# Kernel tuning notes

Hardware: AMD Instinct MI355X
Metric: run time of the kernel (lower is better)

Reference implementation:

```python
import jax
import jax.numpy as jnp
from jax import lax
import numpy as np


D_MODEL = 1024
BATCH = 4
SEQ = 4096
DEPTH = 2

HEAD_DIM = 64
GROUP_HEADS = 4
GROUP_WIDTH = GROUP_HEADS * HEAD_DIM
N_GROUPS = 4
D_MIX = N_GROUPS * GROUP_WIDTH
ROPE_THETA = 500000.0
EPS = 1e-6
Q_BLOCK = 128
N_MEM = 256
XA_HEADS = 4
XA_WIDTH = XA_HEADS * HEAD_DIM
HG_CHUNK = 64
DSA_LATENT = 128
IDX_HEADS = 8
IDX_DIM = 32
DSA_TOPK_MAX = 256
CMP_BLOCK = 32
CMP_STRIDE = 16
CMP_HIDDEN = 256
SLC_BLOCK = 64
SLC_TOPN = 16
WINDOW = 512
ML_CHUNK = 64
CONV_WIDTH = 4
D_FF = -(-8 * D_MODEL // (3 * 256)) * 256

HG_SPLITS = (GROUP_WIDTH,) * 4
DSA_SPLITS = (GROUP_WIDTH, DSA_LATENT, IDX_HEADS * IDX_DIM, IDX_DIM, IDX_HEADS)
NSA_SPLITS = (GROUP_WIDTH,) + (HEAD_DIM,) * 6 + (3 * GROUP_HEADS,)
ML_SPLITS = (2 * GROUP_WIDTH, GROUP_WIDTH, GROUP_WIDTH, GROUP_HEADS, GROUP_HEADS)
GROUP_COLS = (sum(HG_SPLITS), sum(DSA_SPLITS), sum(NSA_SPLITS), sum(ML_SPLITS))
IN_COLS = sum(GROUP_COLS)


F32 = jnp.float32


def split_cols(t, sizes):
    return jnp.split(t, [int(s) for s in np.cumsum(sizes)[:-1]], axis=-1)


def split_heads(t, n):
    return t.reshape(t.shape[:-1] + (n, t.shape[-1] // n))


def rms_norm(t, g):
    t32 = t.astype(F32)
    y = t32 * lax.rsqrt(jnp.mean(t32 * t32, axis=-1, keepdims=True) + EPS)
    return (y * g.astype(F32)).astype(t.dtype)


def partial_rope(t, pos):
    d = t.shape[-1]
    rd = d // 4
    half = rd // 2
    inv = ROPE_THETA ** (-jnp.arange(half, dtype=F32) * 2.0 / rd)
    ang = pos.astype(F32)[:, None] * inv[None, :]
    cos = jnp.cos(ang)[:, None, :].astype(t.dtype)
    sin = jnp.sin(ang)[:, None, :].astype(t.dtype)
    x1, x2 = t[..., :half], t[..., half:rd]
    return jnp.concatenate([x1 * cos - x2 * sin, x2 * cos + x1 * sin, t[..., rd:]], axis=-1)


def masked_softmax(s, mask):
    s = jnp.where(mask, s.astype(F32), -jnp.inf)
    m = jnp.max(s, axis=-1, keepdims=True)
    m = jnp.where(jnp.isfinite(m), m, 0.0)
    e = jnp.exp(s - m)
    den = jnp.sum(e, axis=-1, keepdims=True)
    return e / jnp.where(den > 0, den, 1.0)


def gather_rows(table, idx):
    return jax.vmap(lambda tb, ix: tb[ix])(table, idx)


def causal_conv(t, w, b):
    y = lax.conv_general_dilated(t, w[:, None, :].astype(t.dtype), window_strides=(1,),
                                 padding=[(CONV_WIDTH - 1, 0)],
                                 dimension_numbers=('NWC', 'WIO', 'NWC'),
                                 feature_group_count=t.shape[-1])
    return y + b.astype(t.dtype)


def to_chunks(t, c):
    b_, l_, h_ = t.shape[:3]
    t = t.reshape((b_, l_ // c, c, h_) + t.shape[3:])
    return jnp.moveaxis(t, (1, 3), (0, 2))


def from_chunks(t):
    t = jnp.moveaxis(t, (0, 2), (1, 3))
    return t.reshape((t.shape[0], t.shape[1] * t.shape[2], t.shape[3]) + t.shape[4:])


def unblock(o):
    o = jnp.moveaxis(o, 0, 1)
    return o.reshape((o.shape[0], o.shape[1] * o.shape[2]) + o.shape[3:])


def hgrn2_mixer(cols, lb, o_gain):
    b_, l_ = cols.shape[:2]
    q, f, i, g = split_cols(cols, HG_SPLITS)
    q = split_heads(jax.nn.silu(q), GROUP_HEADS).astype(F32) * HEAD_DIM ** -0.5
    forget = lb + (1.0 - lb) * jax.nn.sigmoid(f.astype(F32))
    k = split_heads(1.0 - forget, GROUP_HEADS)
    logf = split_heads(jnp.log(forget), GROUP_HEADS)
    v = split_heads(i, GROUP_HEADS).astype(F32)
    tri = jnp.tril(jnp.ones((HG_CHUNK, HG_CHUNK), bool))[:, :, None]

    def step(state, inp):
        qc, kc, vc, gc = inp
        bcum = jnp.cumsum(gc, axis=2)
        o_inter = jnp.einsum('bhtk,bhkv->bhtv', qc * jnp.exp(bcum), state)
        diff = bcum[:, :, :, None, :] - bcum[:, :, None, :, :]
        decay = jnp.exp(jnp.where(tri, diff, -jnp.inf))
        attn = jnp.einsum('bhtk,bhsk,bhtsk->bhts', qc, kc, decay)
        out = o_inter + jnp.einsum('bhts,bhsv->bhtv', attn, vc)
        b_last = bcum[:, :, -1:, :]
        state = (jnp.exp(b_last[:, :, 0, :])[..., None] * state
                 + jnp.einsum('bhsk,bhsv->bhkv', kc * jnp.exp(b_last - bcum), vc))
        return state, out

    s0 = jnp.zeros((b_, GROUP_HEADS, HEAD_DIM, HEAD_DIM), F32)
    xs = (to_chunks(q, HG_CHUNK), to_chunks(k, HG_CHUNK), to_chunks(v, HG_CHUNK), to_chunks(logf, HG_CHUNK))
    _, o = lax.scan(step, s0, xs)
    o = rms_norm(from_chunks(o), o_gain).astype(cols.dtype)
    o = o * jax.nn.silu(split_heads(g, GROUP_HEADS))
    return o.reshape(b_, l_, GROUP_WIDTH)


def dsa_mixer(cols, pos, kv_gain, w_uk, w_uv, q_gain, k_gain, idxk_gain):
    b_, l_ = cols.shape[:2]
    q, ckv, iq, ik, iw = split_cols(cols, DSA_SPLITS)
    q = partial_rope(rms_norm(split_heads(q, GROUP_HEADS), q_gain), pos)
    ckv = rms_norm(ckv, kv_gain)
    k = partial_rope(rms_norm(ckv @ w_uk, k_gain)[:, :, None, :], pos)[:, :, 0]
    v = ckv @ w_uv
    iq = partial_rope(split_heads(iq, IDX_HEADS), pos)
    ik = partial_rope(rms_norm(ik, idxk_gain)[:, :, None, :], pos)[:, :, 0]
    iw = iw * (IDX_HEADS ** -0.5 * IDX_DIM ** -0.5)
    topk = min(DSA_TOPK_MAX, l_ // 4)
    key_pos = jnp.arange(l_)

    def block(bi):
        t0 = bi * Q_BLOCK
        qpos = t0 + jnp.arange(Q_BLOCK)
        qb = lax.dynamic_slice_in_dim(q, t0, Q_BLOCK, axis=1)
        iqb = lax.dynamic_slice_in_dim(iq, t0, Q_BLOCK, axis=1)
        iwb = lax.dynamic_slice_in_dim(iw, t0, Q_BLOCK, axis=1)
        rel = jax.nn.relu(jnp.einsum('bthd,bsd->bhts', iqb, ik))
        score = jnp.einsum('bhts,bth->bts', rel, iwb).astype(F32)
        causal = key_pos[None, :] <= qpos[:, None]
        score = jnp.where(causal[None], score, -jnp.inf)
        _, idx = lax.top_k(score, topk)
        k_sel = gather_rows(k, idx)
        v_sel = gather_rows(v, idx)
        s = jnp.einsum('bthd,btkd->bhtk', qb, k_sel) * HEAD_DIM ** -0.5
        p = masked_softmax(s, (idx <= qpos[None, :, None])[:, None]).astype(v.dtype)
        return jnp.einsum('bhtk,btkd->bthd', p, v_sel)

    o = unblock(lax.map(block, jnp.arange(l_ // Q_BLOCK)))
    return o.reshape(b_, l_, GROUP_WIDTH)


def nsa_mixer(cols, pos, pos_k, pos_v, k_w1, k_w2, v_w1, v_w2, q_gain, k_gains):
    b_, l_ = cols.shape[:2]
    scale = HEAD_DIM ** -0.5
    q, kc, vc, ks, vs, kw, vw, gates = split_cols(cols, NSA_SPLITS)
    q = rms_norm(split_heads(q, GROUP_HEADS), q_gain)
    q_rot = partial_rope(q, pos)
    gates = jax.nn.sigmoid(gates.reshape(b_, l_, 3, GROUP_HEADS, 1))

    n_cmp = (l_ - CMP_BLOCK) // CMP_STRIDE + 1
    cmp_idx = np.arange(n_cmp)[:, None] * CMP_STRIDE + np.arange(CMP_BLOCK)[None, :]

    def compress(t, pe, w1, w2):
        blk = (t[:, cmp_idx] + pe).reshape(b_, n_cmp, CMP_BLOCK * HEAD_DIM)
        return jax.nn.relu(blk @ w1) @ w2

    k_cmp = rms_norm(compress(kc, pos_k, k_w1, k_w2), k_gains[0])
    v_cmp = compress(vc, pos_v, v_w1, v_w2)
    cmp_vis = cmp_idx[:, -1][None, :] <= np.arange(l_)[:, None]
    p_cmp = masked_softmax(jnp.einsum('bthd,bjd->bhtj', q, k_cmp) * scale, cmp_vis)
    o_cmp = jnp.einsum('bhtj,bjd->bthd', p_cmp.astype(v_cmp.dtype), v_cmp)

    n_slc = l_ // SLC_BLOCK
    n_sel = min(SLC_TOPN, n_slc)
    st_c = np.arange(n_cmp) * CMP_STRIDE
    st_s = np.arange(n_slc) * SLC_BLOCK
    overlap = ((st_c[:, None] < st_s[None, :] + SLC_BLOCK)
               & (st_c[:, None] + CMP_BLOCK > st_s[None, :])).astype(np.float32)
    imp = jnp.einsum('bhtj,jn->btn', p_cmp, overlap)
    cur = np.arange(l_)[:, None] // SLC_BLOCK
    blk_id = np.arange(n_slc)[None, :]
    forced = (blk_id == 0) | (blk_id == cur) | (blk_id == cur - 1)
    imp = jnp.where(forced, jnp.inf, jnp.where(blk_id > cur, -jnp.inf, imp))
    _, sel = lax.top_k(imp, n_sel)

    k_s = partial_rope(rms_norm(ks, k_gains[1])[:, :, None], pos)[:, :, 0]
    k_blocks = k_s.reshape(b_, n_slc, SLC_BLOCK, HEAD_DIM)
    v_blocks = vs.reshape(b_, n_slc, SLC_BLOCK, HEAD_DIM)
    k_w = partial_rope(rms_norm(kw, k_gains[2])[:, :, None], pos)[:, :, 0]
    k_pad = jnp.pad(k_w, ((0, 0), (WINDOW, 0), (0, 0)))
    v_pad = jnp.pad(vw, ((0, 0), (WINDOW, 0), (0, 0)))

    def block(bi):
        t0 = bi * Q_BLOCK
        qpos = t0 + jnp.arange(Q_BLOCK)
        qb = lax.dynamic_slice_in_dim(q_rot, t0, Q_BLOCK, axis=1)
        sb = lax.dynamic_slice_in_dim(sel, t0, Q_BLOCK, axis=1)
        kb = gather_rows(k_blocks, sb)
        vb = gather_rows(v_blocks, sb)
        kpos = sb[..., None] * SLC_BLOCK + jnp.arange(SLC_BLOCK)
        s = jnp.einsum('bthd,btnsd->bhtns', qb, kb) * scale
        valid = (kpos <= qpos[None, :, None, None])[:, None]
        p = masked_softmax(s.reshape(b_, GROUP_HEADS, Q_BLOCK, n_sel * SLC_BLOCK),
                           valid.reshape(b_, 1, Q_BLOCK, n_sel * SLC_BLOCK))
        p = p.reshape(b_, GROUP_HEADS, Q_BLOCK, n_sel, SLC_BLOCK).astype(vb.dtype)
        o_slc = jnp.einsum('bhtns,btnsd->bthd', p, vb)
        kwb = lax.dynamic_slice_in_dim(k_pad, t0, WINDOW + Q_BLOCK, axis=1)
        vwb = lax.dynamic_slice_in_dim(v_pad, t0, WINDOW + Q_BLOCK, axis=1)
        wpos = t0 - WINDOW + jnp.arange(WINDOW + Q_BLOCK)
        dist = qpos[:, None] - wpos[None, :]
        wvalid = (dist >= 0) & (dist < WINDOW) & (wpos[None, :] >= 0)
        sw = jnp.einsum('bthd,bsd->bhts', qb, kwb) * scale
        pw = masked_softmax(sw, wvalid[None, None]).astype(vwb.dtype)
        o_swa = jnp.einsum('bhts,bsd->bthd', pw, vwb)
        return o_slc, o_swa

    o_slc, o_swa = lax.map(block, jnp.arange(l_ // Q_BLOCK))
    o = gates[:, :, 0] * o_cmp + gates[:, :, 1] * unblock(o_slc) + gates[:, :, 2] * unblock(o_swa)
    return o.reshape(b_, l_, GROUP_WIDTH)


def mlstm_mixer(cols, conv_w, conv_b, i_bias, f_bias, o_gain):
    b_, l_ = cols.shape[:2]
    qk, v, og, ig, fg = split_cols(cols, ML_SPLITS)
# ... rest of the reference not shown
```

## Files before the change

### kernel.hip

```cpp
#include <hip/hip_runtime.h>
#include <hip/hip_bf16.h>
#include <hip/hip_cooperative_groups.h>
#include <cstdio>
namespace cg = cooperative_groups;

#define DI __device__ __forceinline__
typedef unsigned short u16;
typedef unsigned long long u64;
typedef __attribute__((ext_vector_type(8))) short bf16x8;
typedef __attribute__((ext_vector_type(4))) short s16x4;
typedef __attribute__((ext_vector_type(16))) float f32x16;
typedef __attribute__((ext_vector_type(2))) float f32x2;
typedef __attribute__((ext_vector_type(4))) unsigned u32x4;
typedef __attribute__((ext_vector_type(2))) __bf16 bf16x2v;

constexpr int T_TOK = 16384, SEQL = 4096, NBATCH = 4, DM = 1024;
constexpr int NC = 3456;
constexpr int C_HGQ = 0, C_HGF = 256, C_HGI = 512, C_HGG = 768;
constexpr int C_DQ = 1024, C_CKV = 1280, C_IQ = 1408;
constexpr int C_NQ = 1664, C_KC = 1920, C_VC = 1984, C_KS = 2048, C_VS = 2112, C_KW = 2176, C_VW = 2240;
constexpr int C_MQ = 2304, C_MK = 2560, C_MV = 2816, C_MOG = 3072;
constexpr int C_IK = 3328, C_IW = 3360, C_GATES = 3368, C_IG = 3380, C_FG = 3384;
constexpr int IN_COLS = 3388, DFF = 2816;

// ... 14 lines not shown
constexpr size_t OFF_ROPE64 = 4096 + 16384;
constexpr size_t OFF_ROPE32 = OFF_ROPE64 + 4096 * 8 * 8;
constexpr size_t OFF_BIAS1 = OFF_ROPE32 + 4096 * 4 * 8;
constexpr size_t OFF_WB = al256(OFF_BIAS1 + 4096);
constexpr size_t OFF_COLS = al256(OFF_WB + 2 * W_LAYER * 2);
constexpr size_t OFF_H = al256(OFF_COLS + (size_t)T_TOK * NC * 2);
constexpr size_t OFF_HGST = al256(OFF_H + (size_t)T_TOK * 1024 * 2);
constexpr size_t OFF_MLST = al256(OFF_HGST + (size_t)1024 * 4096 * 4);
constexpr size_t OFF_HGD = al256(OFF_MLST + (size_t)1024 * 4096 * 4);
constexpr size_t OFF_MLN = al256(OFF_HGD + 1024 * 64 * 4);
constexpr size_t OFF_MLSC = al256(OFF_MLN + 1024 * 64 * 4);
constexpr size_t OFF_DK = al256(OFF_MLSC + 3 * 1024 * 4);
constexpr size_t OFF_DVT = al256(OFF_DK + (size_t)T_TOK * 64 * 2);
constexpr size_t OFF_VST = al256(OFF_DVT + (size_t)T_TOK * 64 * 2);
constexpr size_t OFF_VWT = al256(OFF_VST + (size_t)T_TOK * 64 * 2);
constexpr size_t OFF_KCMP = al256(OFF_VWT + (size_t)T_TOK * 64 * 2);
constexpr size_t OFF_VCMPT = al256(OFF_KCMP + 4 * 256 * 64 * 2);
constexpr size_t OFF_HID = al256(OFF_VCMPT + 4 * 256 * 64 * 2);
constexpr size_t OFF_MEMH = al256(OFF_HID + 1024 * 512 * 2);
constexpr size_t OFF_MEMKV = al256(OFF_MEMH + 2 * 1024 * 1024 * 2);
constexpr size_t OFF_MEMVT = al256(OFF_MEMKV + 2 * 1024 * 512 * 2);
constexpr size_t OFF_IKC = al256(OFF_MEMVT + 2 * 4 * 256 * 256 * 2);
constexpr size_t OFF_WUKV = al256(OFF_IKC + (size_t)T_TOK * 32 * 2);
constexpr size_t OFF_END = al256(OFF_WUKV + 2 * 128 * 128 * 2);
static_assert(OFF_END <= (size_t)256 * 1024 * 1024, "workspace overflow");
constexpr size_t OFF_XQ = OFF_HGST;
constexpr size_t OFF_XO = OFF_MLST;
constexpr size_t OFF_G = OFF_COLS;

constexpr int SMEM_BYTES = 75776;
constexpr int NPHASE = 28;
#define DBG_SKIP 0
#define DBG_REP -2
#define DBG_SUB 15
#define DBG_ATT_REP 1
#define DBG_EPI_REP 1
#define DBG_SELREP 1
#define DBG_SLC_REP 1
#define DBG_SWA_REP 1
#define DBG_MK0 0
#define DBG_MK1 16

struct Params {
  const float* x; const float* mem; const float* lb_param; const float* norm_mix; const float* w_in; const float* w_out;
  const float* hg_o_gain; const float* dsa_kv_gain; const float* dsa_w_uk; const float* dsa_w_uv; const float* dsa_q_gain;
  const float* dsa_k_gain; const float* dsa_idxk_gain; const float* nsa_pos_k; const float* nsa_pos_v; const float* nsa_k_w1;
  const float* nsa_k_w2; const float* nsa_v_w1; const float* nsa_v_w2; const float* nsa_q_gain; const float* nsa_k_gains;
// ... 51 lines not shown
    const float sn[4] = {c01.y, c01.w, c23.y, c23.w};
    const bool rot = lg < 2 * LPH;
    const bool isx2 = lg >= LPH;
#pragma unroll
    for (int i = 0; i < 4; ++i) {
      float rv = isx2 ? (x[i] * cs[i] + xp[i] * sn[i]) : (x[i] * cs[i] - xp[i] * sn[i]);
      x[i] = rot ? rv : x[i];
    }
  }
}

DI int map_in(int n) {
  if (n < 1664) return n;
  if (n < 2304) return n + 40;
  if (n < 3328) return n + 52;
  if (n < 3360) return 1664 + (n - 3328);
  if (n < 3368) return 1696 + (n - 3360);
  if (n < 3380) return 2344 + (n - 3368);
  if (n < 3388) return n;
  return -1;
}
DI int map_w13(int n) { int blk = n >> 6, w = n & 63; return w < 32 ? blk * 32 + w : 2816 + blk * 32 + (w - 32); }

DI void job_convert(const float* src, int K, int Nsrc, u16* dst, int mode, int tile_n, int tile_k, float* sm) {
  const int tid = otid(), tx = tid & 15, ty = tid >> 4;
  int n = tile_n * 64 + tx * 4;
  int sn = mode == 0 ? n : (mode == 1 ? map_in(n) : map_w13(n));
  float4 v[4];
#pragma unroll
  for (int i = 0; i < 4; ++i) {
    int kl = ty + 16 * i;
    v[i] = sn >= 0 ? *(const float4*)(src + (size_t)(tile_k * 64 + kl) * Nsrc + sn) : make_float4(0.f, 0.f, 0.f, 0.f);
  }
#pragma unroll
  for (int i = 0; i < 4; ++i) {
    int kl = ty + 16 * i;
    sm[kl * 65 + tx * 4 + 0] = v[i].x; sm[kl * 65 + tx * 4 + 1] = v[i].y; sm[kl * 65 + tx * 4 + 2] = v[i].z; sm[kl * 65 + tx * 4 + 3] = v[i].w;
  }
  __syncthreads();
  int row = tid >> 2, seg = tid & 3;
  unsigned pk[8];
#pragma unroll
  for (int i = 0; i < 8; ++i) pk[i] = pack2(sm[(seg * 16 + 2 * i) * 65 + row], sm[(seg * 16 + 2 * i + 1) * 65 + row]);
  uint4* d = (uint4*)(dst + (size_t)(tile_n * 64 + row) * K + tile_k * 64 + seg * 16);
  d[0] = make_uint4(pk[0], pk[1], pk[2], pk[3]);
  d[1] = make_uint4(pk[4], pk[5], pk[6], pk[7]);
}

DI void job_rmsnorm(const float* X, const float* gain, u16* H, float* copy_out, int row0) {
  const int tid = otid(), lane = tid & 63, w = tid >> 6;
  for (int i = 0; i < 4; ++i) {
    int row = row0 + w * 4 + i;
    const float4* xr = (const float4*)(X + (size_t)row * 1024);
    float4 v[4];
    float ss = 0.f;
#pragma unroll
    for (int j = 0; j < 4; ++j) { v[j] = xr[lane + 64 * j]; ss += v[j].x * v[j].x + v[j].y * v[j].y + v[j].z * v[j].z + v[j].w * v[j].w; }
    ss = wave_sum(ss);
    float rstd = rsqrtf(ss * (1.f / 1024.f) + 1e-6f);
#pragma unroll
    for (int j = 0; j < 4; ++j) {
      float4 g = ((const float4*)gain)[lane + 64 * j];
      uint2 o; o.x = pack2(v[j].x * rstd * g.x, v[j].y * rstd * g.y); o.y = pack2(v[j].z * rstd * g.z, v[j].w * rstd * g.w);
      *(uint2*)(H + (size_t)row * 1024 + (lane + 64 * j) * 4) = o;
      if (copy_out) ((float4*)(copy_out + (size_t)row * 1024))[lane + 64 * j] = v[j];
    }
  }
}

template <int EPI, int AMODE>
DI void gemm_tile(const u16* __restrict__ A, int lda, const u16* __restrict__ Bt, int K, int tm, int tn, char* smem,
                  void* Cp, int ldc, const float* bias, int coff, int kt0 = 0, int kt1 = -1) {
  u16* As = (u16*)smem;
  u16* Bs = As + 2 * 128 * 72;
  const int tid = otid(), lane = tid & 63, w = tid >> 6;
  const int r = lane & 31, h = lane >> 5, wm = w >> 1, wn = w & 1;
  const int lrow = tid >> 3, lseg = tid & 7;
  const u16* ap[4];
  const u16* bp[4];
#pragma unroll
  for (int i = 0; i < 4; ++i) {
    int row = tm * 128 + lrow + 32 * i;
    if (AMODE == 0) ap[i] = A + (size_t)row * lda + lseg * 8;
    else { int m = row < 1019 ? row : 1019; int b = m / 255, j = m % 255; ap[i] = A + ((size_t)(b * 4096 + 16 * j)) * NC + coff + lseg * 8; }
    bp[i] = Bt + (size_t)(tn * 128 + lrow + 32 * i) * K + lseg * 8;
  }
  const size_t akstep = AMODE == 0 ? 64 : NC;
  f32x16 acc[2][2];
#pragma unroll
  for (int a = 0; a < 2; ++a)
#pragma unroll
    for (int b = 0; b < 2; ++b) acc[a][b] = zero16();
  u32x4 ra[4], rb[4];
#pragma unroll
  for (int i = 0; i < 4; ++i) { ra[i] = *(const u32x4*)(ap[i] + (size_t)kt0 * akstep); rb[i] = *(const u32x4*)(bp[i] + (size_t)kt0 * 64); }
#pragma unroll
  for (int i = 0; i < 4; ++i) {
    *(u32x4*)(As + (lrow + 32 * i) * 72 + lseg * 8) = ra[i];
    *(u32x4*)(Bs + (lrow + 32 * i) * 72 + lseg * 8) = rb[i];
  }
  __syncthreads();
  const int nk = kt1 < 0 ? K / 64 : kt1;
  for (int kt = kt0; kt < nk; ++kt) {
    const int cur = (kt - kt0) & 1;
    if (kt + 1 < nk) {
#pragma unroll
      for (int i = 0; i < 4; ++i) { ra[i] = *(const u32x4*)(ap[i] + (size_t)(kt + 1) * akstep); rb[i] = *(const u32x4*)(bp[i] + (size_t)(kt + 1) * 64); }
    }
    const u16* Ac = As + cur * 128 * 72;
    const u16* Bc = Bs + cur * 128 * 72;
#pragma unroll
    for (int s = 0; s < 4; ++s) {
      bf16x8 af[2], bfr[2];
#pragma unroll
      for (int mt = 0; mt < 2; ++mt) af[mt] = *(const bf16x8*)(Ac + (wm * 64 + mt * 32 + r) * 72 + s * 16 + h * 8);
#pragma unroll
      for (int nt = 0; nt < 2; ++nt) bfr[nt] = *(const bf16x8*)(Bc + (wn * 64 + nt * 32 + r) * 72 + s * 16 + h * 8);
#pragma unroll
      for (int mt = 0; mt < 2; ++mt)
#pragma unroll
        for (int nt = 0; nt < 2; ++nt) acc[mt][nt] = MFMA_BF(af[mt], bfr[nt], acc[mt][nt]);
    }
    if (kt + 1 < nk) {
      u16* An = As + (cur ^ 1) * 128 * 72;
      u16* Bn = Bs + (cur ^ 1) * 128 * 72;
#pragma unroll
      for (int i = 0; i < 4; ++i) {
        *(u32x4*)(An + (lrow + 32 * i) * 72 + lseg * 8) = ra[i];
        *(u32x4*)(Bn + (lrow + 32 * i) * 72 + lseg * 8) = rb[i];
      }
    }
    __syncthreads();
  }
  for (int erep = 0; erep < ((EPI == 0 || EPI == 2) ? DBG_EPI_REP : 1); ++erep)
#pragma unroll
  for (int mt = 0; mt < 2; ++mt) {
#pragma unroll
    for (int reg = 0; reg < 16; ++reg) {
      int row = tm * 128 + wm * 64 + mt * 32 + crow(reg, h);
      if (EPI == 0) {
        u16* C = (u16*)Cp;
#pragma unroll
        for (int nt = 0; nt < 2; ++nt) C[(size_t)row * ldc + tn * 128 + wn * 64 + nt * 32 + r] = f2bf(acc[mt][nt][reg]);
      } else if (EPI == 1) {
        float* C = (float*)Cp;
#pragma unroll
        for (int nt = 0; nt < 2; ++nt) { float* q = C + (size_t)row * ldc + tn * 128 + wn * 64 + nt * 32 + r; *q = *q + acc[mt][nt][reg]; }
      } else if (EPI == 2) {
        u16* C = (u16*)Cp;
        float a = acc[mt][0][reg], b = acc[mt][1][reg];
        C[(size_t)row * ldc + (tn * 2 + wn) * 32 + r] = f2bf(siluf_(a) * b);
      } else {
        u16* C = (u16*)Cp;
        if (row < 1020) {
#pragma unroll
          for (int nt = 0; nt < 2; ++nt) {
// ... 144 lines not shown
  if (kt < ntile) { const u16* kp = ikc + (size_t)(kt * 32 + r) * 32 + h * 8; n0 = *(const bf16x8*)kp; n1 = *(const bf16x8*)(kp + 16); }
  for (; kt < ntile; kt += 4) {
    bf16x8 kf0 = n0, kf1 = n1;
    if (kt + 4 < ntile) { const u16* kp = ikc + (size_t)((kt + 4) * 32 + r) * 32 + h * 8; n0 = *(const bf16x8*)kp; n1 = *(const bf16x8*)(kp + 16); }
    f32x16 sc;
    dsa_scores(sc, kf0, kf1, h, iqrow, wq);
#pragma unroll
    for (int reg = 0; reg < 16; ++reg) {
      const int sidx = kt * 32 + crow(reg, h);
      const unsigned ok = okey_of(sc[reg]);
      bool sel = sidx <= tq;
      unsigned digit;
      if (MODE == 0) { digit = ok >> 24; }
      else if (MODE == 1) { sel = sel && ((ok >> shm) == mhi); digit = (ok >> shd) & 255u; }
      else { const unsigned ri = 4095u - (unsigned)sidx; sel = sel && (ok == mhi) && (last_idx ? ((ri >> 4) == mlo) : true); digit = last_idx ? (ri & 15u) : (ri >> 4); }
      const int addr = sel ? (r * 257 + (int)digit) : (32 * 257 + lane);
      atomicAdd(&hist[addr], 1u);
    }
  }
}

constexpr int DSA_CAP = 64;

DI void job_dsa(const Params& p, int layer, int b, int tt, char* smem) {
  const int tid = otid(), lane = tid & 63, w = tid >> 6, r = lane & 31, h = lane >> 5;
  const int t0 = tt * 32, ntile = tt + 1;
  u16* cols = (u16*)(PWS + OFF_COLS);
  const u16* cb = cols + (size_t)b * SEQL * NC;
  const u16* ikc = (const u16*)(PWS + OFF_IKC) + (size_t)b * SEQL * 32;
  unsigned* hist = (unsigned*)smem;
  unsigned* candk = (unsigned*)smem;
  unsigned* candi = (unsigned*)(smem + 8192);
  unsigned* candn = (unsigned*)(smem + 16384);
  u16* Qs = (u16*)smem;
  u16* kvs = (u16*)(smem + 18432);
  unsigned* maskw = (unsigned*)(smem + 37888);
  unsigned* segs = (unsigned*)(smem + 54272);
  unsigned* prehi = (unsigned*)(smem + 55296);
  unsigned* prelo = (unsigned*)(smem + 55424);
  unsigned* need = (unsigned*)(smem + 55552);
  int* flags = (int*)(smem + 55680);
  const float2* rope64 = (const float2*)(PWS + OFF_ROPE64);

  const u16* qrow = cb + (size_t)(t0 + r) * NC;
  u16* iqs = (u16*)(smem + 55808);
  for (int i = 0; i < 4; ++i) {
    int c = tid + 256 * i; int row = c >> 5, seg = c & 31;
    *(u32x4*)(iqs + row * 296 + seg * 8) = *(const u32x4*)(cb + (size_t)(t0 + row) * NC + C_IQ + seg * 8);
  }
  const u16* iqrow = iqs + r * 296;
  float wq[8];
  { float a[4], c[4]; load4bf(qrow + C_IW, a); load4bf(qrow + C_IW + 4, c);
#pragma unroll
    for (int i = 0; i < 4; ++i) { wq[i] = 0.5f * a[i]; wq[4 + i] = 0.5f * c[i]; } }

  if (tid < 32) { prehi[tid] = 0; prelo[tid] = 0; int nd = t0 + tid + 1; need[tid] = nd < 256 ? nd : 256; }
  if (tid < 16) flags[tid] = 0;
  __syncthreads();
  {
    int row = tid >> 3, lg = tid & 7;
    const u16* wr = cb + (size_t)(t0 + row) * NC + C_IW;
    float acc4[4] = {0.f, 0.f, 0.f, 0.f};
#pragma unroll
    for (int hh = 0; hh < 8; ++hh) {
      float wv = 0.5f * bf2f(wr[hh]);
      float x[4]; load4bf(iqs + row * 296 + hh * 32 + lg * 4, x);
// ... 84 lines not shown
    unsigned thi = prehi[r], tlo = prelo[r];
    if (lastpass < 3) thi <<= (24 - 8 * lastpass);
    if (lastpass < 4) tlo = 0; else if (lastpass == 4) tlo <<= 4;
    int kt = w;
    bf16x8 n0, n1;
    if (kt < ntile) { const u16* kp = ikc + (size_t)(kt * 32 + r) * 32 + h * 8; n0 = *(const bf16x8*)kp; n1 = *(const bf16x8*)(kp + 16); }
    for (; kt < ntile; kt += 4) {
      bf16x8 kf0 = n0, kf1 = n1;
      if (kt + 4 < ntile) { const u16* kp = ikc + (size_t)((kt + 4) * 32 + r) * 32 + h * 8; n0 = *(const bf16x8*)kp; n1 = *(const bf16x8*)(kp + 16); }
      f32x16 sc;
      dsa_scores(sc, kf0, kf1, h, iqrow, wq);
      unsigned word = 0;
#pragma unroll
      for (int reg = 0; reg < 16; ++reg) {
        const int sidx = kt * 32 + crow(reg, h);
        const unsigned ok = okey_of(sc[reg]);
        const unsigned ri = 4095u - (unsigned)sidx;
        bool sel = (sidx <= tq) && (ok > thi || (ok == thi && ri >= tlo));
        word |= sel ? (1u << crow(reg, h)) : 0u;
      }
      word |= __shfl_xor(word, 32);
      if (h == 0) maskw[kt * 32 + r] = word;
    }
  }
  __syncthreads();
  {
    const int tokbase = b * SEQL + t0;
    auto src = [&](int slot, int rr) { return cols + (size_t)(tokbase + rr) * NC + C_DQ + slot * 64; };
    auto posf = [&](int slot, int rr) { return t0 + rr; };
    stage_q(Qs, src, posf, p.dsa_q_gain + layer * 64, true, true, rope64, 0.125f * 1.44269504f);
  }
  __syncthreads();
  bf16x8 qf[4];
  load_qfrags(qf, Qs, w, r, h);
  AttnAcc acc; attn_init(acc);
  const u16* Kb = (const u16*)(PWS + OFF_DK) + (size_t)b * SEQL * 64;
  const u16* Vtb = (const u16*)(PWS + OFF_DVT) + (size_t)b * 64 * SEQL;
  for (int rep = 0; rep < DBG_ATT_REP; ++rep) { attn_init(acc);
  attn_run(acc, qf, Kb, 64, SEQL - 1, Vtb, SEQL, ntile, [&](int i) { return i; }, [&](int kt) { return maskw[kt * 32 + r]; }, kvs); }
  float lt = acc.l + __shfl_xor(acc.l, 32);
  float inv = lt > 0.f ? 1.f / lt : 0.f;
  u16* mixed = (u16*)(PWS + OFF_H);
  u16* orow = mixed + (size_t)(b * SEQL + t0 + r) * 1024 + 256 + w * 64;
#pragma unroll
  for (int g = 0; g < 4; ++g) {
    float x0[4], x1[4];
// ... 101 lines not shown
  if (tid == 0) {
    unsigned lo = 0, hi = 0;
    for (int i = 0; i < 32; ++i) { lo |= selm[2 * i]; hi |= selm[2 * i + 1]; }
    int cnt = 0;
    for (int n = 0; n < 64; ++n) {
      bool on = n < 32 ? ((lo >> n) & 1u) : ((hi >> (n - 32)) & 1u);
      if (on) { if (2 * n <= tt) tlist[cnt++] = 2 * n; if (2 * n + 1 <= tt) tlist[cnt++] = 2 * n + 1; }
    }
    nlist[0] = cnt;
  }
  const u16* grow = cb + (size_t)t * NC + C_GATES;
  float g0 = sigmoidf_(bf2f(grow[w])), g1 = sigmoidf_(bf2f(grow[4 + w])), g2 = sigmoidf_(bf2f(grow[8 + w]));
  f32x16 out0, out1;
#pragma unroll
  for (int reg = 0; reg < 16; ++reg) { out0[reg] = g0 * inv_c * ac.o0[reg]; out1[reg] = g0 * inv_c * ac.o1[reg]; }
  __syncthreads();
  stage_q(Qs, src, posf, p.nsa_q_gain + layer * 64, true, true, rope64, qscale);
  __syncthreads();
  load_qfrags(qf, Qs, w, r, h);
  const unsigned mylo = selm[2 * r], myhi = selm[2 * r + 1];
  const int nsl = nlist[0];
  {
    AttnAcc as; attn_init(as);
    const u16* Kb = cb + C_KS;
    const u16* Vtb = (const u16*)(PWS + OFF_VST) + (size_t)b * 64 * SEQL;
    for (int rep = 0; rep < DBG_SLC_REP; ++rep) { attn_init(as);
    attn_run(as, qf, Kb, NC, SEQL - 1, Vtb, SEQL, nsl, [&](int i) { return tlist[i]; },
             [&](int kt) { int n = kt >> 1; bool sel = n < 32 ? ((mylo >> n) & 1u) : ((myhi >> (n - 32)) & 1u); return sel ? lowmask(t - kt * 32 + 1) : 0u; }, kvs); }
    float l2 = as.l + __shfl_xor(as.l, 32);
    float inv = l2 > 0.f ? 1.f / l2 : 0.f;
#pragma unroll
    for (int reg = 0; reg < 16; ++reg) { out0[reg] += g1 * inv * as.o0[reg]; out1[reg] += g1 * inv * as.o1[reg]; }
  }
  {
    AttnAcc aw; attn_init(aw);
    const u16* Kb = cb + C_KW;
    const u16* Vtb = (const u16*)(PWS + OFF_VWT) + (size_t)b * 64 * SEQL;
    const int klo = tt - 16 > 0 ? tt - 16 : 0;
    for (int rep = 0; rep < DBG_SWA_REP; ++rep) { attn_init(aw);
    attn_run(aw, qf, Kb, NC, SEQL - 1, Vtb, SEQL, tt - klo + 1, [&](int i) { return klo + i; },
             [&](int kt) { int lo = t - 511 - kt * 32; unsigned lm = lo <= 0 ? 0xffffffffu : (lo >= 32 ? 0u : (0xffffffffu << lo)); return lowmask(t - kt * 32 + 1) & lm; }, kvs); }
    float l2 = aw.l + __shfl_xor(aw.l, 32);
    float inv = l2 > 0.f ? 1.f / l2 : 0.f;
#pragma unroll
    for (int reg = 0; reg < 16; ++reg) { out0[reg] += g2 * inv * aw.o0[reg]; out1[reg] += g2 * inv * aw.o1[reg]; }
  }
  u16* mixed = (u16*)(PWS + OFF_H);
  u16* orow = mixed + (size_t)(b * SEQL + t) * 1024 + 512 + w * 64;
#pragma unroll
  for (int g = 0; g < 4; ++g) {
    float x0[4], x1[4];
#pragma unroll
    for (int i = 0; i < 4; ++i) { x0[i] = out0[4 * g + i]; x1[i] = out1[4 * g + i]; }
    store4bf(orow + 8 * g + 4 * h, x0);
    store4bf(orow + 32 + 8 * g + 4 * h, x1);
  }
}

DI void job_xattn(const Params& p, int layer, int b, int hd, int tq, char* smem) {
  const int tid = otid(), lane = tid & 63, w = tid >> 6, r = lane & 31, h = lane >> 5;
  u16* Qs = (u16*)smem;
  u16* kvs = (u16*)(smem + 18432);
  const u16* xq = (const u16*)(PWS + OFF_XQ);
// ... 18 lines not shown
#pragma unroll
    for (int i = 0; i < 4; ++i) { x0[i] = a.o0[4 * g + i] * inv; x1[i] = a.o1[4 * g + i] * inv; }
    store4bf(orow + 8 * g + 4 * h, x0);
    store4bf(orow + 32 + 8 * g + 4 * h, x1);
  }
}

DI void job_prep(const Params& p, int layer, int job, char* smem) {
  const int tid = otid();
  const int tok0 = job * 32;
  const int b = tok0 >> 12, pos0 = tok0 & 4095;
  u16* cols = (u16*)(PWS + OFF_COLS);
  const float2* rope64 = (const float2*)(PWS + OFF_ROPE64);
  const float2* rope32 = (const float2*)(PWS + OFF_ROPE32);
  float* ckvn = (float*)smem;
  float* kpre = ckvn + 32 * 128;
  float* vbuf = kpre + 32 * 64;
  for (int it = 0; it < 4; ++it) {
    int row = it * 16 + (tid >> 4), lg = tid & 15;
    int tk = row >> 1, which = row & 1;
    u16* ptr = cols + (size_t)(tok0 + tk) * NC + (which ? C_KW : C_KS) + lg * 4;
    float x[4]; load4bf(ptr, x);
    rowop<64>(x, lg, p.nsa_k_gains + layer * 192 + (which ? 128 : 64), true, true, pos0 + tk, rope64);
    store4bf(ptr, x);
  }
  for (int it = 0; it < 8; ++it) {
    int row = it * 32 + (tid >> 3), lg = tid & 7;
    int tk = row >> 3, hh = row & 7;
    u16* ptr = cols + (size_t)(tok0 + tk) * NC + C_IQ + hh * 32 + lg * 4;
    float x[4]; load4bf(ptr, x);
    rowop<32>(x, lg, nullptr, false, true, pos0 + tk, rope32);
    store4bf(ptr, x);
  }
  {
    int tk = tid >> 3, lg = tid & 7;
    u16* ptr = cols + (size_t)(tok0 + tk) * NC + C_IK + lg * 4;
    float x[4]; load4bf(ptr, x);
    rowop<32>(x, lg, p.dsa_idxk_gain + layer * 32, true, true, pos0 + tk, rope32);
    store4bf((u16*)(PWS + OFF_IKC) + (size_t)(tok0 + tk) * 32 + lg * 4, x);
  }
  u16* ckvb = (u16*)smem;
  for (int it = 0; it < 4; ++it) {
    int tk = it * 8 + (tid >> 5), lg = tid & 31;
    float x[4]; load4bf(cols + (size_t)(tok0 + tk) * NC + C_CKV + lg * 4, x);
    rowop<128>(x, lg, p.dsa_kv_gain + layer * 128, true, false, 0, rope64);
    store4bf(ckvb + tk * 136 + lg * 4, x);
  }
// ... 591 lines not shown
  __shared__ __attribute__((aligned(16))) char smem[SMEM_BYTES];
  int* s_job = (int*)(smem + SMEM_BYTES - 16);
  volatile LAS unsigned* xst = (volatile LAS unsigned*)(smem + SMEM_BYTES - 32);
  if (otid() == 0) { xst[0] = 0u; xst[1] = 0u; }
  __syncthreads();
  XcdBarrier xb = xcd_barrier_post((unsigned*)(p.ws + OFF_BAR), xst);
  int* ctr0 = (int*)(PWS + OFF_CTR);
  u16* WB = (u16*)(PWS + OFF_WB);
  u16* cols = (u16*)(PWS + OFF_COLS);
  u16* Hb = (u16*)(PWS + OFF_H);
  const int tid = otid();

  for (int ph2 = 0; ph2 < 2 * NPHASE; ++ph2) {
    const int ph = ph2 >> 1;
    const int layer = ph == 0 ? 0 : (ph - 1) / 14;
    const int kind = ph == 0 ? -1 : (ph - 1) % 14;
    if ((ph2 & 1) && DBG_REP == 99) { xcd_barrier(xb); continue; }
    if ((ph2 & 1) && kind != DBG_REP) continue;
    int* ctr = ctr0 + ((ph2 & 1) ? 32 : 0);
    const int sub = (ph2 & 1) ? DBG_SUB : 15;
    const u16* WL = WB + (size_t)layer * W_LAYER;
    int j;
    if (ph == 0) {
      const int NBIAS = 64, NUKV = 2, NROPE = 192, NMEM = 128, NCONV = 3744 * 2, NX = 1024;
      const int total = NBIAS + NUKV + NROPE + NMEM + NCONV + NX;
      while ((j = next_job(&ctr[ph], s_job)) < total) {
        if (j < NBIAS) {
          int l = j >> 5, kv = (j >> 4) & 1, ng = j & 15;
          const float* pe = (kv ? p.nsa_pos_v : p.nsa_pos_k) + (size_t)l * 2048;
          const float* w1 = (kv ? p.nsa_v_w1 : p.nsa_k_w1) + (size_t)l * 2048 * 256;
          int nl = tid & 15, kp = tid >> 4;
          float a = 0.f;
#pragma unroll 8
          for (int k = kp * 128; k < kp * 128 + 128; ++k) a = fmaf(pe[k], w1[(size_t)k * 256 + ng * 16 + nl], a);
          float* red = (float*)smem;
          red[kp * 16 + nl] = a;
          __syncthreads();
          if (tid < 16) {
            float t = 0.f;
            for (int q = 0; q < 16; ++q) t += red[q * 16 + tid];
            ((float*)(PWS + OFF_BIAS1))[(l * 2 + kv) * 256 + ng * 16 + tid] = t;
          }
        } else if ((j -= NBIAS) < NUKV) {
          u16* wt = (u16*)(PWS + OFF_WUKV) + (size_t)j * 128 * 128;
          const float* uk = p.dsa_w_uk + (size_t)j * 128 * 64;
          const float* uv = p.dsa_w_uv + (size_t)j * 128 * 64;
          for (int e = tid; e < 128 * 128; e += 256) { int n = e >> 7, k = e & 127; wt[e] = f2bf(n < 64 ? uk[k * 64 + n] : uv[k * 64 + (n - 64)]); }
        } else if ((j -= NUKV) < NROPE) {
          int e = j * 256 + tid;
          int pos = e / 12, f = e % 12;
          float inv = f < 8 ? exp2f(-(float)f * (18.931568569324174f / 8.f)) : exp2f(-(float)(f - 8) * (18.931568569324174f / 4.f));
          float angf = (float)pos * inv;
          double ang = (double)angf;
          double k = rint(ang * 0.15915494309189535);
          float rr = (float)(ang - k * 6.283185307179586);
          float2 cs = make_float2(cosf(rr), sinf(rr));
          if (f < 8) ((float2*)(PWS + OFF_ROPE64))[pos * 8 + f] = cs; else ((float2*)(PWS + OFF_ROPE32))[pos * 4 + (f - 8)] = cs;
        } else if ((j -= NROPE) < NMEM) {
          int l = j >> 6, row0 = (j & 63) * 16;
          job_rmsnorm(p.mem, p.norm_mem + l * 1024, (u16*)(PWS + OFF_MEMH) + (size_t)l * 1024 * 1024, nullptr, row0);
        } else if ((j -= NMEM) < NCONV) {
          int l = j / 3744, q = j % 3744;
          const float* src; int K, Nsrc, mode, ntn; size_t dst;
          if (q < 864) { src = p.w_in + (size_t)l * 1024 * IN_COLS; K = 1024; Nsrc = IN_COLS; mode = 1; dst = WO_IN; ntn = 54; }
          else if ((q -= 864) < 256) { src = p.w_out + (size_t)l * 1024 * 1024; K = 1024; Nsrc = 1024; mode = 0; dst = WO_OUT; ntn = 16; }
          else if ((q -= 256) < 64) { src = p.xa_wq + (size_t)l * 1024 * 256; K = 1024; Nsrc = 256; mode = 0; dst = WO_Q; ntn = 4; }
          else if ((q -= 64) < 128) { src = p.xa_wkv + (size_t)l * 1024 * 512; K = 1024; Nsrc = 512; mode = 0; dst = WO_KV; ntn = 8; }
          else if ((q -= 128) < 64) { src = p.xa_wo + (size_t)l * 256 * 1024; K = 256; Nsrc = 1024; mode = 0; dst = WO_O; ntn = 16; }
          else if ((q -= 64) < 1408) { src = p.ffn_w13 + (size_t)l * 1024 * 5632; K = 1024; Nsrc = 5632; mode = 2; dst = WO_13; ntn = 88; }
          else if ((q -= 1408) < 704) { src = p.ffn_w2 + (size_t)l * 2816 * 1024; K = 2816; Nsrc = 1024; mode = 0; dst = WO_2; ntn = 16; }
          else if ((q -= 704) < 128) { src = p.nsa_k_w1 + (size_t)l * 2048 * 256; K = 2048; Nsrc = 256; mode = 0; dst = WO_KW1; ntn = 4; }
          else { q -= 128; src = p.nsa_v_w1 + (size_t)l * 2048 * 256; K = 2048; Nsrc = 256; mode = 0; dst = WO_VW1; ntn = 4; }
          job_convert(src, K, Nsrc, WB + (size_t)l * W_LAYER + dst, mode, q % ntn, q / ntn, (float*)smem);
        } else {
          j -= NCONV;
          job_rmsnorm(p.x, p.norm_mix, Hb, p.out, j * 16);
        }
      }
    } else if (kind == 0) {
      const int NG = 128 * 27, NM = layer == 0 ? 2 * 8 * 4 : 0;
      while ((j = next_job(&ctr[ph], s_job)) < NG + NM) {
        if (j < NG) gemm_tile<0, 0>(Hb, 1024, WL + WO_IN, 1024, j / 27, j % 27, smem, cols, NC, nullptr, 0);
        else { int q = j - NG; int l = q >> 5, tm = (q >> 2) & 7, tn = q & 3;
          gemm_tile<0, 0>((const u16*)(PWS + OFF_MEMH) + (size_t)l * 1024 * 1024, 1024, WB + (size_t)l * W_LAYER + WO_KV, 1024, tm, tn, smem,
                          (u16*)(PWS + OFF_MEMKV) + (size_t)l * 1024 * 512, 512, nullptr, 0); }
      }
    } else if (kind == 1) {
      const int NP = 512, NM = layer == 0 ? 64 : 0;
      while ((j = next_job(&ctr[ph], s_job)) < NP + NM) {
        if (j < NP) job_prep(p, layer, j, smem); else job_memkv_post(p, j - NP, smem);
      }
    } else if (kind == 2) {
      const int ND = 512, NCG = 32, NML = 1024, NHG = 1024;
      while ((j = next_job(&ctr[ph], s_job)) < ND + NCG + NML + NHG) {
        if (j < ND) { if (sub & 1) job_dsa(p, layer, j & 3, 127 - (j >> 2), smem); }
        else if ((j -= ND) < NCG) { if (sub & 2) {
          int kv = j >> 4, tm = (j >> 1) & 7, tn = j & 1;
          gemm_tile<3, 1>(cols, 0, WL + (kv ? WO_VW1 : WO_KW1), 2048, tm, tn, smem, (u16*)(PWS + OFF_HID) + kv * 256, 512,
                          (const float*)(PWS + OFF_BIAS1) + (layer * 2 + kv) * 256, kv ? C_VC : C_KC); }
        } else if ((j -= NCG) < NML) { if (sub & 4) job_ml_A(p, layer, j, smem); }
        else { if (sub & 8) job_hg_A(p, layer, j - NML, smem); }
      }
    } else if (kind == 3) {
      const int NS = 256, NC2 = 128;
      while ((j = next_job(&ctr[ph], s_job)) < 2 * NS + NC2) {
        if (j < NS) job_ml_scan(p, j); else if (j < 2 * NS) job_hg_scan(p, j - NS); else job_cmp2(p, layer, j - 2 * NS, smem);
      }
    } else if (kind == 4) {
      const int NN = 512, NML = 1024, NHG = 1024;
      while ((j = next_job(&ctr[ph], s_job)) < NN + NML + NHG) {
        if (j < NN) { if (sub & 1) job_nsa(p, layer, j & 3, 127 - (j >> 2), smem); }
        else if ((j -= NN) < NML) { if (sub & 2) job_ml_C(p, layer, j, smem); }
        else { if (sub & 4) job_hg_C(p, layer, j - NML, smem); }
      }
    } else if (kind == 5) {
      if (!(DBG_SKIP & 1)) while ((j = next_job(&ctr[ph], s_job)) < 128 * 8) gemm_tile<1, 0>(Hb, 1024, WL + WO_OUT, 1024, j >> 3, j & 7, smem, p.out, 1024, nullptr, 0, DBG_MK0, DBG_MK1);
    } else if (kind == 6 || kind == 10 || kind == 13) {
      if (kind == 13 && layer == 1) {   }
      else {
        const float* g = kind == 6 ? p.norm_xa + layer * 1024 : (kind == 10 ? p.norm_ffn + layer * 1024 : p.norm_mix + (layer + 1) * 1024);
        while ((j = next_job(&ctr[ph], s_job)) < 1024) job_rmsnorm(p.out, g, Hb, nullptr, j * 16);
      }
    } else if (kind == 7) {
      while ((j = next_job(&ctr[ph], s_job)) < 128 * 2) gemm_tile<0, 0>(Hb, 1024, WL + WO_Q, 1024, j >> 1, j & 1, smem, (u16*)(PWS + OFF_XQ), 256, nullptr, 0);
    } else if (kind == 8) {
      while ((j = next_job(&ctr[ph], s_job)) < 512) job_xattn(p, layer, j >> 7, (j >> 5) & 3, j & 31, smem);
    } else if (kind == 9) {
      if (!(DBG_SKIP & 2)) while ((j = next_job(&ctr[ph], s_job)) < 128 * 8) gemm_tile<1, 0>((const u16*)(PWS + OFF_XO), 256, WL + WO_O, 256, j >> 3, j & 7, smem, p.out, 1024, nullptr, 0);
    } else if (kind == 11) {
// ... 32 lines not shown
```

Measured before the change: 3.486 ms.

## Split DSA into mask and attention phases, async LDS GEMM loads, compact NSA keys

Several changes at once. The GEMM tile now loads A and B with global_load_lds straight into an XOR-swizzled LDS layout, dropping the register staging and the padded stride. The DSA job is split: the first phase computes the selection mask and writes it to global scratch, and the attention part runs in the following phase alongside the scans. Rotated NSA selection and window keys go to compact 64-wide buffers instead of being written back into the wide column array, and the weight conversion jobs each handle 256 K rows instead of 64. Risks include more global traffic for the mask and extra workspace, plus raised register and shared-memory pressure in the larger convert jobs.

```diff
diff --git a/kernel.hip b/kernel.hip
--- a/kernel.hip
+++ b/kernel.hip
@@ -60,7 +60,9 @@
 constexpr size_t OFF_MEMVT = al256(OFF_MEMKV + 2 * 1024 * 512 * 2);
 constexpr size_t OFF_IKC = al256(OFF_MEMVT + 2 * 4 * 256 * 256 * 2);
 constexpr size_t OFF_WUKV = al256(OFF_IKC + (size_t)T_TOK * 32 * 2);
-constexpr size_t OFF_END = al256(OFF_WUKV + 2 * 128 * 128 * 2);
+constexpr size_t OFF_KSC = al256(OFF_WUKV + 2 * 128 * 128 * 2);
+constexpr size_t OFF_KWC = al256(OFF_KSC + (size_t)T_TOK * 64 * 2);
+constexpr size_t OFF_END = al256(OFF_KWC + (size_t)T_TOK * 64 * 2);
 static_assert(OFF_END <= (size_t)256 * 1024 * 1024, "workspace overflow");
 constexpr size_t OFF_XQ = OFF_HGST;
 constexpr size_t OFF_XO = OFF_MLST;
@@ -158,29 +160,34 @@
 }
 DI int map_w13(int n) { int blk = n >> 6, w = n & 63; return w < 32 ? blk * 32 + w : 2816 + blk * 32 + (w - 32); }
 
-DI void job_convert(const float* src, int K, int Nsrc, u16* dst, int mode, int tile_n, int tile_k, float* sm) {
+DI void job_convert(const float* src, int K, int Nsrc, u16* dst, int mode, int tile_n, int tile_k4, float* sm) {
   const int tid = otid(), tx = tid & 15, ty = tid >> 4;
   int n = tile_n * 64 + tx * 4;
   int sn = mode == 0 ? n : (mode == 1 ? map_in(n) : map_w13(n));
-  float4 v[4];
-#pragma unroll
-  for (int i = 0; i < 4; ++i) {
+  float4 v[16];
+#pragma unroll
+  for (int i = 0; i < 16; ++i) {
     int kl = ty + 16 * i;
-    v[i] = sn >= 0 ? *(const float4*)(src + (size_t)(tile_k * 64 + kl) * Nsrc + sn) : make_float4(0.f, 0.f, 0.f, 0.f);
-  }
-#pragma unroll
-  for (int i = 0; i < 4; ++i) {
+    v[i] = sn >= 0 ? *(const float4*)(src + (size_t)(tile_k4 * 256 + kl) * Nsrc + sn) : make_float4(0.f, 0.f, 0.f, 0.f);
+  }
+#pragma unroll
+  for (int i = 0; i < 16; ++i) {
     int kl = ty + 16 * i;
-    sm[kl * 65 + tx * 4 + 0] = v[i].x; sm[kl * 65 + tx * 4 + 1] = v[i].y; sm[kl * 65 + tx * 4 + 2] = v[i].z; sm[kl * 65 + tx * 4 + 3] = v[i].w;
+    float* t = sm + (kl >> 6) * (64 * 65) + (kl & 63) * 65 + tx * 4;
+    t[0] = v[i].x; t[1] = v[i].y; t[2] = v[i].z; t[3] = v[i].w;
   }
   __syncthreads();
   int row = tid >> 2, seg = tid & 3;
-  unsigned pk[8];
-#pragma unroll
-  for (int i = 0; i < 8; ++i) pk[i] = pack2(sm[(seg * 16 + 2 * i) * 65 + row], sm[(seg * 16 + 2 * i + 1) * 65 + row]);
-  uint4* d = (uint4*)(dst + (size_t)(tile_n * 64 + row) * K + tile_k * 64 + seg * 16);
-  d[0] = make_uint4(pk[0], pk[1], pk[2], pk[3]);
-  d[1] = make_uint4(pk[4], pk[5], pk[6], pk[7]);
+#pragma unroll
+  for (int q = 0; q < 4; ++q) {
+    const float* t = sm + q * (64 * 65);
+    unsigned pk[8];
+#pragma unroll
+    for (int i = 0; i < 8; ++i) pk[i] = pack2(t[(seg * 16 + 2 * i) * 65 + row], t[(seg * 16 + 2 * i + 1) * 65 + row]);
+    uint4* d = (uint4*)(dst + (size_t)(tile_n * 64 + row) * K + tile_k4 * 256 + q * 64 + seg * 16);
+    d[0] = make_uint4(pk[0], pk[1], pk[2], pk[3]);
+    d[1] = make_uint4(pk[4], pk[5], pk[6], pk[7]);
+  }
 }
 
 DI void job_rmsnorm(const float* X, const float* gain, u16* H, float* copy_out, int row0) {
@@ -207,19 +214,20 @@
 template <int EPI, int AMODE>
 DI void gemm_tile(const u16* __restrict__ A, int lda, const u16* __restrict__ Bt, int K, int tm, int tn, char* smem,
                   void* Cp, int ldc, const float* bias, int coff, int kt0 = 0, int kt1 = -1) {
-  u16* As = (u16*)smem;
-  u16* Bs = As + 2 * 128 * 72;
+  char* As = smem;
+  char* Bs = smem + 32768;
   const int tid = otid(), lane = tid & 63, w = tid >> 6;
   const int r = lane & 31, h = lane >> 5, wm = w >> 1, wn = w & 1;
-  const int lrow = tid >> 3, lseg = tid & 7;
+  const int lr8 = lane >> 3, lc = (lane & 7) ^ lr8;
   const u16* ap[4];
   const u16* bp[4];
 #pragma unroll
-  for (int i = 0; i < 4; ++i) {
-    int row = tm * 128 + lrow + 32 * i;
-    if (AMODE == 0) ap[i] = A + (size_t)row * lda + lseg * 8;
-    else { int m = row < 1019 ? row : 1019; int b = m / 255, j = m % 255; ap[i] = A + ((size_t)(b * 4096 + 16 * j)) * NC + coff + lseg * 8; }
-    bp[i] = Bt + (size_t)(tn * 128 + lrow + 32 * i) * K + lseg * 8;
+  for (int q = 0; q < 4; ++q) {
+    int rowl = (w * 4 + q) * 8 + lr8;
+    int row = tm * 128 + rowl;
+    if (AMODE == 0) ap[q] = A + (size_t)row * lda + lc * 8;
+    else { int m = row < 1019 ? row : 1019; int b = m / 255, j = m % 255; ap[q] = A + ((size_t)(b * 4096 + 16 * j)) * NC + coff + lc * 8; }
+    bp[q] = Bt + (size_t)(tn * 128 + rowl) * K + lc * 8;
   }
   const size_t akstep = AMODE == 0 ? 64 : NC;
   f32x16 acc[2][2];
@@ -227,47 +235,34 @@
   for (int a = 0; a < 2; ++a)
 #pragma unroll
     for (int b = 0; b < 2; ++b) acc[a][b] = zero16();
-  u32x4 ra[4], rb[4];
-#pragma unroll
-  for (int i = 0; i < 4; ++i) { ra[i] = *(const u32x4*)(ap[i] + (size_t)kt0 * akstep); rb[i] = *(const u32x4*)(bp[i] + (size_t)kt0 * 64); }
-#pragma unroll
-  for (int i = 0; i < 4; ++i) {
-    *(u32x4*)(As + (lrow + 32 * i) * 72 + lseg * 8) = ra[i];
-    *(u32x4*)(Bs + (lrow + 32 * i) * 72 + lseg * 8) = rb[i];
-  }
-  __syncthreads();
   const int nk = kt1 < 0 ? K / 64 : kt1;
+#define G_ISSUE(BUF, KT) _Pragma("unroll") for (int q = 0; q < 4; ++q) { \
+    __builtin_amdgcn_global_load_lds((const unsigned*)(ap[q] + (size_t)(KT) * akstep), (unsigned*)(As + (BUF) * 16384 + (w * 4 + q) * 1024), 16, 0, 0); \
+    __builtin_amdgcn_global_load_lds((const unsigned*)(bp[q] + (size_t)(KT) * 64), (unsigned*)(Bs + (BUF) * 16384 + (w * 4 + q) * 1024), 16, 0, 0); }
+  const int r7 = r & 7;
+  G_ISSUE(0, kt0)
+  __syncthreads();
   for (int kt = kt0; kt < nk; ++kt) {
     const int cur = (kt - kt0) & 1;
-    if (kt + 1 < nk) {
-#pragma unroll
-      for (int i = 0; i < 4; ++i) { ra[i] = *(const u32x4*)(ap[i] + (size_t)(kt + 1) * akstep); rb[i] = *(const u32x4*)(bp[i] + (size_t)(kt + 1) * 64); }
-    }
-    const u16* Ac = As + cur * 128 * 72;
-    const u16* Bc = Bs + cur * 128 * 72;
+    if (kt + 1 < nk) { G_ISSUE(cur ^ 1, kt + 1) }
+    const char* Ac = As + cur * 16384;
+    const char* Bc = Bs + cur * 16384;
 #pragma unroll
     for (int s = 0; s < 4; ++s) {
+      const int co = ((2 * s + h) ^ r7) * 16;
       bf16x8 af[2], bfr[2];
 #pragma unroll
-      for (int mt = 0; mt < 2; ++mt) af[mt] = *(const bf16x8*)(Ac + (wm * 64 + mt * 32 + r) * 72 + s * 16 + h * 8);
-#pragma unroll
-      for (int nt = 0; nt < 2; ++nt) bfr[nt] = *(const bf16x8*)(Bc + (wn * 64 + nt * 32 + r) * 72 + s * 16 + h * 8);
+      for (int mt = 0; mt < 2; ++mt) af[mt] = *(const bf16x8*)(Ac + (wm * 64 + mt * 32 + r) * 128 + co);
+#pragma unroll
+      for (int nt = 0; nt < 2; ++nt) bfr[nt] = *(const bf16x8*)(Bc + (wn * 64 + nt * 32 + r) * 128 + co);
 #pragma unroll
       for (int mt = 0; mt < 2; ++mt)
 #pragma unroll
         for (int nt = 0; nt < 2; ++nt) acc[mt][nt] = MFMA_BF(af[mt], bfr[nt], acc[mt][nt]);
     }
-    if (kt + 1 < nk) {
-      u16* An = As + (cur ^ 1) * 128 * 72;
-      u16* Bn = Bs + (cur ^ 1) * 128 * 72;
-#pragma unroll
-      for (int i = 0; i < 4; ++i) {
-        *(u32x4*)(An + (lrow + 32 * i) * 72 + lseg * 8) = ra[i];
-        *(u32x4*)(Bn + (lrow + 32 * i) * 72 + lseg * 8) = rb[i];
-      }
-    }
     __syncthreads();
   }
+#undef G_ISSUE
   for (int erep = 0; erep < ((EPI == 0 || EPI == 2) ? DBG_EPI_REP : 1); ++erep)
 #pragma unroll
   for (int mt = 0; mt < 2; ++mt) {
@@ -458,7 +453,7 @@
 
 constexpr int DSA_CAP = 64;
 
-DI void job_dsa(const Params& p, int layer, int b, int tt, char* smem) {
+DI void job_dsa(const Params& p, int layer, int b, int tt, char* smem, int mode) {
   const int tid = otid(), lane = tid & 63, w = tid >> 6, r = lane & 31, h = lane >> 5;
   const int t0 = tt * 32, ntile = tt + 1;
   u16* cols = (u16*)(PWS + OFF_COLS);
@@ -478,6 +473,8 @@
   int* flags = (int*)(smem + 55680);
   const float2* rope64 = (const float2*)(PWS + OFF_ROPE64);
 
+  unsigned* gmask = (unsigned*)((u16*)(PWS + OFF_H) + (size_t)(b * SEQL + t0) * 1024 + 256);
+  if (mode == 0) {
   const u16* qrow = cb + (size_t)(t0 + r) * NC;
   u16* iqs = (u16*)(smem + 55808);
   for (int i = 0; i < 4; ++i) {
@@ -608,6 +605,17 @@
       word |= __shfl_xor(word, 32);
       if (h == 0) maskw[kt * 32 + r] = word;
     }
+  }
+  __syncthreads();
+  for (int i = 0; i < 16; ++i) {
+    int idx = tid + 256 * i; int rr = idx >> 7, kt = idx & 127;
+    if (kt < ntile) gmask[(size_t)rr * 512 + kt] = maskw[kt * 32 + rr];
+  }
+  return;
+  }
+  for (int i = 0; i < 16; ++i) {
+    int idx = tid + 256 * i; int rr = idx >> 7, kt = idx & 127;
+    if (kt < ntile) maskw[kt * 32 + rr] = gmask[(size_t)rr * 512 + kt];
   }
   __syncthreads();
   {
@@ -755,10 +763,10 @@
   const int nsl = nlist[0];
   {
     AttnAcc as; attn_init(as);
-    const u16* Kb = cb + C_KS;
+    const u16* Kb = (const u16*)(PWS + OFF_KSC) + (size_t)b * SEQL * 64;
     const u16* Vtb = (const u16*)(PWS + OFF_VST) + (size_t)b * 64 * SEQL;
     for (int rep = 0; rep < DBG_SLC_REP; ++rep) { attn_init(as);
-    attn_run(as, qf, Kb, NC, SEQL - 1, Vtb, SEQL, nsl, [&](int i) { return tlist[i]; },
+    attn_run(as, qf, Kb, 64, SEQL - 1, Vtb, SEQL, nsl, [&](int i) { return tlist[i]; },
              [&](int kt) { int n = kt >> 1; bool sel = n < 32 ? ((mylo >> n) & 1u) : ((myhi >> (n - 32)) & 1u); return sel ? lowmask(t - kt * 32 + 1) : 0u; }, kvs); }
     float l2 = as.l + __shfl_xor(as.l, 32);
     float inv = l2 > 0.f ? 1.f / l2 : 0.f;
@@ -767,11 +775,11 @@
   }
   {
     AttnAcc aw; attn_init(aw);
-    const u16* Kb = cb + C_KW;
+    const u16* Kb = (const u16*)(PWS + OFF_KWC) + (size_t)b * SEQL * 64;
     const u16* Vtb = (const u16*)(PWS + OFF_VWT) + (size_t)b * 64 * SEQL;
     const int klo = tt - 16 > 0 ? tt - 16 : 0;
     for (int rep = 0; rep < DBG_SWA_REP; ++rep) { attn_init(aw);
-    attn_run(aw, qf, Kb, NC, SEQL - 1, Vtb, SEQL, tt - klo + 1, [&](int i) { return klo + i; },
+    attn_run(aw, qf, Kb, 64, SEQL - 1, Vtb, SEQL, tt - klo + 1, [&](int i) { return klo + i; },
              [&](int kt) { int lo = t - 511 - kt * 32; unsigned lm = lo <= 0 ? 0xffffffffu : (lo >= 32 ? 0u : (0xffffffffu << lo)); return lowmask(t - kt * 32 + 1) & lm; }, kvs); }
     float l2 = aw.l + __shfl_xor(aw.l, 32);
     float inv = l2 > 0.f ? 1.f / l2 : 0.f;
@@ -836,7 +844,7 @@
     u16* ptr = cols + (size_t)(tok0 + tk) * NC + (which ? C_KW : C_KS) + lg * 4;
     float x[4]; load4bf(ptr, x);
     rowop<64>(x, lg, p.nsa_k_gains + layer * 192 + (which ? 128 : 64), true, true, pos0 + tk, rope64);
-    store4bf(ptr, x);
+    store4bf((u16*)(PWS + (which ? OFF_KWC : OFF_KSC)) + (size_t)(tok0 + tk) * 64 + lg * 4, x);
   }
   for (int it = 0; it < 8; ++it) {
     int row = it * 32 + (tid >> 3), lg = tid & 7;
@@ -1474,7 +1482,7 @@
     const u16* WL = WB + (size_t)layer * W_LAYER;
     int j;
     if (ph == 0) {
-      const int NBIAS = 64, NUKV = 2, NROPE = 192, NMEM = 128, NCONV = 3744 * 2, NX = 1024;
+      const int NBIAS = 64, NUKV = 2, NROPE = 192, NMEM = 128, NCONV = 936 * 2, NX = 1024;
       const int total = NBIAS + NUKV + NROPE + NMEM + NCONV + NX;
       while ((j = next_job(&ctr[ph], s_job)) < total) {
         if (j < NBIAS) {
@@ -1512,17 +1520,17 @@
           int l = j >> 6, row0 = (j & 63) * 16;
           job_rmsnorm(p.mem, p.norm_mem + l * 1024, (u16*)(PWS + OFF_MEMH) + (size_t)l * 1024 * 1024, nullptr, row0);
         } else if ((j -= NMEM) < NCONV) {
-          int l = j / 3744, q = j % 3744;
+          int l = j / 936, q = j % 936;
           const float* src; int K, Nsrc, mode, ntn; size_t dst;
-          if (q < 864) { src = p.w_in + (size_t)l * 1024 * IN_COLS; K = 1024; Nsrc = IN_COLS; mode = 1; dst = WO_IN; ntn = 54; }
-          else if ((q -= 864) < 256) { src = p.w_out + (size_t)l * 1024 * 1024; K = 1024; Nsrc = 1024; mode = 0; dst = WO_OUT; ntn = 16; }
-          else if ((q -= 256) < 64) { src = p.xa_wq + (size_t)l * 1024 * 256; K = 1024; Nsrc = 256; mode = 0; dst = WO_Q; ntn = 4; }
-          else if ((q -= 64) < 128) { src = p.xa_wkv + (size_t)l * 1024 * 512; K = 1024; Nsrc = 512; mode = 0; dst = WO_KV; ntn = 8; }
-          else if ((q -= 128) < 64) { src = p.xa_wo + (size_t)l * 256 * 1024; K = 256; Nsrc = 1024; mode = 0; dst = WO_O; ntn = 16; }
-          else if ((q -= 64) < 1408) { src = p.ffn_w13 + (size_t)l * 1024 * 5632; K = 1024; Nsrc = 5632; mode = 2; dst = WO_13; ntn = 88; }
-          else if ((q -= 1408) < 704) { src = p.ffn_w2 + (size_t)l * 2816 * 1024; K = 2816; Nsrc = 1024; mode = 0; dst = WO_2; ntn = 16; }
-          else if ((q -= 704) < 128) { src = p.nsa_k_w1 + (size_t)l * 2048 * 256; K = 2048; Nsrc = 256; mode = 0; dst = WO_KW1; ntn = 4; }
-          else { q -= 128; src = p.nsa_v_w1 + (size_t)l * 2048 * 256; K = 2048; Nsrc = 256; mode = 0; dst = WO_VW1; ntn = 4; }
+          if (q < 216) { src = p.w_in + (size_t)l * 1024 * IN_COLS; K = 1024; Nsrc = IN_COLS; mode = 1; dst = WO_IN; ntn = 54; }
+          else if ((q -= 216) < 64) { src = p.w_out + (size_t)l * 1024 * 1024; K = 1024; Nsrc = 1024; mode = 0; dst = WO_OUT; ntn = 16; }
+          else if ((q -= 64) < 16) { src = p.xa_wq + (size_t)l * 1024 * 256; K = 1024; Nsrc = 256; mode = 0; dst = WO_Q; ntn = 4; }
+          else if ((q -= 16) < 32) { src = p.xa_wkv + (size_t)l * 1024 * 512; K = 1024; Nsrc = 512; mode = 0; dst = WO_KV; ntn = 8; }
+          else if ((q -= 32) < 16) { src = p.xa_wo + (size_t)l * 256 * 1024; K = 256; Nsrc = 1024; mode = 0; dst = WO_O; ntn = 16; }
+          else if ((q -= 16) < 352) { src = p.ffn_w13 + (size_t)l * 1024 * 5632; K = 1024; Nsrc = 5632; mode = 2; dst = WO_13; ntn = 88; }
+          else if ((q -= 352) < 176) { src = p.ffn_w2 + (size_t)l * 2816 * 1024; K = 2816; Nsrc = 1024; mode = 0; dst = WO_2; ntn = 16; }
+          else if ((q -= 176) < 32) { src = p.nsa_k_w1 + (size_t)l * 2048 * 256; K = 2048; Nsrc = 256; mode = 0; dst = WO_KW1; ntn = 4; }
+          else { q -= 32; src = p.nsa_v_w1 + (size_t)l * 2048 * 256; K = 2048; Nsrc = 256; mode = 0; dst = WO_VW1; ntn = 4; }
           job_convert(src, K, Nsrc, WB + (size_t)l * W_LAYER + dst, mode, q % ntn, q / ntn, (float*)smem);
         } else {
           j -= NCONV;
@@ -1545,7 +1553,7 @@
     } else if (kind == 2) {
       const int ND = 512, NCG = 32, NML = 1024, NHG = 1024;
       while ((j = next_job(&ctr[ph], s_job)) < ND + NCG + NML + NHG) {
-        if (j < ND) { if (sub & 1) job_dsa(p, layer, j & 3, 127 - (j >> 2), smem); }
+        if (j < ND) { if (sub & 1) job_dsa(p, layer, j & 3, 127 - (j >> 2), smem, 0); }
         else if ((j -= ND) < NCG) { if (sub & 2) {
           int kv = j >> 4, tm = (j >> 1) & 7, tn = j & 1;
           gemm_tile<3, 1>(cols, 0, WL + (kv ? WO_VW1 : WO_KW1), 2048, tm, tn, smem, (u16*)(PWS + OFF_HID) + kv * 256, 512,
@@ -1555,8 +1563,9 @@
       }
     } else if (kind == 3) {
       const int NS = 256, NC2 = 128;
-      while ((j = next_job(&ctr[ph], s_job)) < 2 * NS + NC2) {
-        if (j < NS) job_ml_scan(p, j); else if (j < 2 * NS) job_hg_scan(p, j - NS); else job_cmp2(p, layer, j - 2 * NS, smem);
+      while ((j = next_job(&ctr[ph], s_job)) < 512 + 2 * NS + NC2) {
+        if (j < 512) job_dsa(p, layer, j & 3, 127 - (j >> 2), smem, 1);
+        else if ((j -= 512) < NS) job_ml_scan(p, j); else if (j < 2 * NS) job_hg_scan(p, j - NS); else job_cmp2(p, layer, j - 2 * NS, smem);
       }
     } else if (kind == 4) {
       const int NN = 512, NML = 1024, NHG = 1024;
```

Result: faster. 3.168 ms (-9.1%).
